# Performance work log

Hardware: AMD Instinct MI355X
Metric: run time of the kernel (lower is better)

## Reference

```python
"""Hybrid bidirectional encoder block (1 layer) applied to two request groups with shared weights.

Inputs:
  x_prompt (BATCH, SEQ, D_MODEL), x_sample (DEC_BATCH, DEC_SEQ, D_MODEL)
  weights stacked over DEPTH (leading axis).
Outputs:
  (y_prompt (BATCH, SEQ, D_MODEL), y_sample (DEC_BATCH, DEC_SEQ, D_MODEL))

Per layer (post-norm, DeepNorm residual scaling):
  proj = h @ w_in -> [pool channels | q | k | v]
  mix  = concat(multi-scale pooling mixer, 2-D neighbourhood attention) @ w_out
  h    = LN(alpha*h + mix)
  h    = LN(alpha*h + gated ConvFFN(h))
16 learned meta tokens are prepended (after which an input LayerNorm is applied) and dropped at the end.
"""
import jax, jax.numpy as jnp
from jax import lax

D_MODEL = 2048
BATCH = 2
SEQ = 4096
DEPTH = 1
DEC_BATCH = 2
DEC_SEQ = 8192

N_META = 16
GRID_W = 64
MAX_KH = 8
KW = 16
D_POOL = D_MODEL // 2
D_ATTN = D_MODEL - D_POOL
N_POOL_GROUPS = 4
POOL_WINDOWS = (2, 4, 8, 16)
POOL_GROUP_DIM = D_POOL // N_POOL_GROUPS
HEAD_DIM = 64
N_HEADS = D_ATTN // HEAD_DIM
D_FF = ((8 * D_MODEL // 3 + 127) // 128) * 128
CONV_W = 3
LN_EPS = 1e-5
RPB_ROWS = 2 * MAX_KH - 1
RPB_COLS = 2 * KW - 1
DEEPNORM_ALPHA = float((2 * DEPTH) ** 0.25)
DEEPNORM_BETA = float((8 * DEPTH) ** -0.25)


def layernorm(x, g, b):
    xf = x.astype(jnp.float32)
    mu = jnp.mean(xf, axis=-1, keepdims=True)
    var = jnp.mean(jnp.square(xf - mu), axis=-1, keepdims=True)
    y = (xf - mu) * lax.rsqrt(var + LN_EPS) * g.astype(jnp.float32) + b.astype(jnp.float32)
    return y.astype(x.dtype)


def multi_scale_pool(u, w_pool, pool_scale):
    """u: (B, L, D_POOL). Centred mean over window w (count excludes padding) minus the token,
    per channel group, then per-group linear map and per-channel scale."""
    B, L, _ = u.shape
    uf = u.astype(jnp.float32)
    cs = jnp.concatenate([jnp.zeros((B, 1, D_POOL), jnp.float32), jnp.cumsum(uf, axis=1)], axis=1)
    t = jnp.arange(L)
    diffs = []
    for g, w in enumerate(POOL_WINDOWS):
        sl = slice(g * POOL_GROUP_DIM, (g + 1) * POOL_GROUP_DIM)
        lo = jnp.clip(t - w // 2, 0, L)
        hi = jnp.clip(t - w // 2 + w, 0, L)
        cnt = (hi - lo).astype(jnp.float32)[None, :, None]
        mean = (cs[:, hi, sl] - cs[:, lo, sl]) / cnt
        diffs.append(mean - uf[:, :, sl])
    m = jnp.stack(diffs, axis=2).astype(u.dtype)
    y = jnp.einsum('blgc,gce->blge', m, w_pool).reshape(B, L, D_POOL)
    return y * pool_scale


def _softmax_split(s_loc, s_meta):
    n_loc = s_loc.shape[-1]
    p = jax.nn.softmax(jnp.concatenate([s_loc, s_meta], axis=-1), axis=-1)
    return p[..., :n_loc], p[..., n_loc:]


def neighbourhood_attention(q, k, v, rpb, meta_bias):
    """q, k, v: (B, L, H, Dh) with L = N_META + T. Grid tokens attend to the clamped
    kh x KW neighbourhood plus all meta tokens; meta tokens attend to the meta tokens plus
    the top-left kh x KW grid window. Returns (B, L, H, Dh)."""
    B, L, H, Dh = q.shape
    T = L - N_META
    rows = T // GRID_W
    kh = min(MAX_KH, rows)
    scale = HEAD_DIM ** -0.5
    f32 = jnp.float32
    rpb = rpb.astype(f32)
    meta_b = meta_bias.astype(f32)[None, :, None, :]

    qm, km, vm = q[:, :N_META], k[:, :N_META], v[:, :N_META]
    qg = q[:, N_META:].reshape(B, rows, GRID_W, H, Dh)
    kg = k[:, N_META:].reshape(B, rows, GRID_W, H, Dh)
    vg = v[:, N_META:].reshape(B, rows, GRID_W, H, Dh)

    cols = jnp.arange(GRID_W)
    col_start = jnp.clip(cols - KW // 2, 0, GRID_W - KW)
    col_idx = col_start[:, None] + jnp.arange(KW)[None, :]
    dc_idx = col_idx - cols[:, None] + (KW - 1)

    def row_block(r):
        rs = jnp.clip(r - kh // 2, 0, rows - kh)
        k_rows = lax.dynamic_slice_in_dim(kg, rs, kh, axis=1)
        v_rows = lax.dynamic_slice_in_dim(vg, rs, kh, axis=1)
        k_win = k_rows[:, :, col_idx]
        v_win = v_rows[:, :, col_idx]
        q_row = lax.dynamic_index_in_dim(qg, r, axis=1, keepdims=False)
        dr_idx = rs + jnp.arange(kh) - r + (MAX_KH - 1)
        bias = rpb[:, dr_idx[None, :, None], dc_idx[:, None, :]]
        s_loc = jnp.einsum('bchd,bkcwhd->bhckw', q_row, k_win).astype(f32) * scale + bias[None]
        s_meta = jnp.einsum('bchd,bmhd->bhcm', q_row, km).astype(f32) * scale + meta_b
        p_loc, p_meta = _softmax_split(s_loc.reshape(B, H, GRID_W, kh * KW), s_meta)
        p_loc = p_loc.reshape(B, H, GRID_W, kh, KW).astype(v.dtype)
        out = (jnp.einsum('bhckw,bkcwhd->bchd', p_loc, v_win)
               + jnp.einsum('bhcm,bmhd->bchd', p_meta.astype(v.dtype), vm))
        return out

    y_grid = lax.map(row_block, jnp.arange(rows))
    y_grid = jnp.moveaxis(y_grid, 0, 1).reshape(B, T, H, Dh)

    k0 = kg[:, :kh, :KW]
    v0 = vg[:, :kh, :KW]
    bias0 = rpb[:, (MAX_KH - 1) + jnp.arange(kh)][:, :, (KW - 1) + jnp.arange(KW)]
    s_loc0 = jnp.einsum('bmhd,bkwhd->bhmkw', qm, k0).astype(f32) * scale + bias0[None, :, None]
    s_meta0 = jnp.einsum('bmhd,bnhd->bhmn', qm, km).astype(f32) * scale + meta_b
    p_loc0, p_meta0 = _softmax_split(s_loc0.reshape(B, H, N_META, kh * KW), s_meta0)
    p_loc0 = p_loc0.reshape(B, H, N_META, kh, KW).astype(v.dtype)
    y_meta = (jnp.einsum('bhmkw,bkwhd->bmhd', p_loc0, v0)
              + jnp.einsum('bhmn,bnhd->bmhd', p_meta0.astype(v.dtype), vm))
    return jnp.concatenate([y_meta, y_grid], axis=1)


def conv_gated_ffn(h, w_up, b_up, conv_w, conv_b, w_down):
    z = h @ w_up + b_up
    zp = jnp.pad(z, ((0, 0), (1, 1), (0, 0)))
    z = zp[:, :-2] * conv_w[0] + zp[:, 1:-1] * conv_w[1] + zp[:, 2:] * conv_w[2] + conv_b
    a, g = jnp.split(z, 2, axis=-1)
    return (a * jax.nn.gelu(g, approximate=False)) @ w_down


def encode(x, meta_tokens, ln_in_g, ln_in_b, w_in, w_pool, pool_scale, rpb, meta_bias,
           w_out, ln1_g, ln1_b, w_up, b_up, conv_w, conv_b, w_down, ln2_g, ln2_b):
    B, T, D = x.shape
    meta = jnp.broadcast_to(meta_tokens[None].astype(x.dtype), (B, N_META, D))
    h = layernorm(jnp.concatenate([meta, x], axis=1), ln_in_g, ln_in_b)
    L = h.shape[1]
    for l in range(DEPTH):
        proj = h @ w_in[l]
        u = proj[..., :D_POOL]
        q = proj[..., D_POOL:D_POOL + D_ATTN].reshape(B, L, N_HEADS, HEAD_DIM)
        k = proj[..., D_POOL + D_ATTN:D_POOL + 2 * D_ATTN].reshape(B, L, N_HEADS, HEAD_DIM)
        v = proj[..., D_POOL + 2 * D_ATTN:].reshape(B, L, N_HEADS, HEAD_DIM)
        y_pool = multi_scale_pool(u, w_pool[l], pool_scale[l])
        y_attn = neighbourhood_attention(q, k, v, rpb[l], meta_bias[l]).reshape(B, L, D_ATTN)
        mix = jnp.concatenate([y_pool, y_attn], axis=-1) @ w_out[l]
        h = layernorm(DEEPNORM_ALPHA * h + mix, ln1_g[l], ln1_b[l])
        ffn = conv_gated_ffn(h, w_up[l], b_up[l], conv_w[l], conv_b[l], w_down[l])
        h = layernorm(DEEPNORM_ALPHA * h + ffn, ln2_g[l], ln2_b[l])
    return h[:, N_META:]


def setup_inputs(seed: int = 0) -> dict:
    key = jax.random.key(seed)
    ks = jax.random.split(key, 20)
    f32 = jnp.float32

    def nrm(k, shape, s):
        return jax.random.normal(k, shape, f32) * s

    n_in = D_POOL + 3 * D_ATTN
    col_scale = jnp.concatenate([jnp.ones((D_POOL + 2 * D_ATTN,), f32),
                                 jnp.full((D_ATTN,), DEEPNORM_BETA, f32)])
    return {
        "x_prompt": nrm(ks[0], (BATCH, SEQ, D_MODEL), 1.0),
        "x_sample": nrm(ks[1], (DEC_BATCH, DEC_SEQ, D_MODEL), 1.0),
        "meta_tokens": nrm(ks[2], (N_META, D_MODEL), 1.0),
        "ln_in_g": 1.0 + nrm(ks[3], (D_MODEL,), 0.02),
        "ln_in_b": nrm(ks[4], (D_MODEL,), 0.02),
        "w_in": nrm(ks[5], (DEPTH, D_MODEL, n_in), D_MODEL ** -0.5) * col_scale,
        "w_pool": nrm(ks[6], (DEPTH, N_POOL_GROUPS, POOL_GROUP_DIM, POOL_GROUP_DIM), POOL_GROUP_DIM ** -0.5),
        "pool_scale": 1.0 + nrm(ks[7], (DEPTH, D_POOL), 0.02),
        "rpb": nrm(ks[8], (DEPTH, N_HEADS, RPB_ROWS, RPB_COLS), 0.1),
        "meta_bias": nrm(ks[9], (DEPTH, N_HEADS, N_META), 0.1),
        "w_out": nrm(ks[10], (DEPTH, D_POOL + D_ATTN, D_MODEL), (D_POOL + D_ATTN) ** -0.5 * DEEPNORM_BETA),
        "ln1_g": 1.0 + nrm(ks[11], (DEPTH, D_MODEL), 0.02),
        "ln1_b": nrm(ks[12], (DEPTH, D_MODEL), 0.02),
        "w_up": nrm(ks[13], (DEPTH, D_MODEL, 2 * D_FF), D_MODEL ** -0.5),
        "b_up": nrm(ks[14], (DEPTH, 2 * D_FF), 0.01),
        "conv_w": nrm(ks[15], (DEPTH, CONV_W, 2 * D_FF), CONV_W ** -0.5),
        "conv_b": nrm(ks[16], (DEPTH, 2 * D_FF), 0.01),
        "w_down": nrm(ks[17], (DEPTH, D_FF, D_MODEL), D_FF ** -0.5 * DEEPNORM_BETA),
        "ln2_g": 1.0 + nrm(ks[18], (DEPTH, D_MODEL), 0.02),
        "ln2_b": nrm(ks[19], (DEPTH, D_MODEL), 0.02),
    }


def reference(x_prompt, x_sample, meta_tokens, ln_in_g, ln_in_b, w_in, w_pool, pool_scale, rpb,
              meta_bias, w_out, ln1_g, ln1_b, w_up, b_up, conv_w, conv_b, w_down, ln2_g, ln2_b):
    y_prompt = encode(x_prompt, meta_tokens, ln_in_g, ln_in_b, w_in, w_pool, pool_scale, rpb,
                      meta_bias, w_out, ln1_g, ln1_b, w_up, b_up, conv_w, conv_b, w_down, ln2_g, ln2_b)
    y_sample = encode(x_sample, meta_tokens, ln_in_g, ln_in_b, w_in, w_pool, pool_scale, rpb,
                      meta_bias, w_out, ln1_g, ln1_b, w_up, b_up, conv_w, conv_b, w_down, ln2_g, ln2_b)
    return (y_prompt, y_sample)
```

## Files before the change

kernel.hip:

```cpp
#include <hip/hip_runtime.h>
#include <hip/hip_cooperative_groups.h>
#include <cstdio>
#include <cstdint>
namespace cg = cooperative_groups;

constexpr int DM = 2048, NIN = 4096, DFF = 5504, NUP = 2 * DFF;
constexpr int R_TOT = 24640;
constexpr int G_TOT = 24576;
constexpr float LN_EPS = 1e-5f;
constexpr float ALPHA = 1.189207115002721f;
__device__ __forceinline__ int seq_of_row(int R) { return (R >= 4112) + (R >= 8224) + (R >= 16432); }
__device__ __forceinline__ int seq_start(int s) { return s == 0 ? 0 : s == 1 ? 4112 : s == 2 ? 8224 : 16432; }
__device__ __forceinline__ int seq_len(int s) { return s < 2 ? 4112 : 8208; }
__device__ __forceinline__ int grid_start(int s) { return s == 0 ? 0 : s == 1 ? 4096 : s == 2 ? 8192 : 16384; }

constexpr size_t MiB = 1u << 20;
constexpr size_t WS_WIN = 0, WS_WOUT = 16 * MiB, WS_WUP = 24 * MiB, WS_WDN = 67 * MiB, WS_SIDE = 89 * MiB;
constexpr size_t WS_H1 = 90 * MiB + 4096;
constexpr size_t WS_H0 = 189 * MiB, WS_PROJ = 287 * MiB, WS_ACT = 189 * MiB, WS_END = 481 * MiB;

constexpr int LDS_BYTES = 147456;
constexpr int XCH_OFF = 131072;
namespace pg8 {
#define PG8_LAS __attribute__((address_space(3)))
typedef unsigned short bf16_t;
typedef short bf16x8 __attribute__((ext_vector_type(8)));
typedef float f32x4 __attribute__((ext_vector_type(4)));
typedef unsigned u32x4 __attribute__((ext_vector_type(4)));
constexpr int BM = 256, BK = 64, HALF = 128, HTB = HALF * BK * 2  , STAGE_BYTES = 8 * HTB, NXCD = 8, WGM = 8;

__host__ __device__ __forceinline__ int lds_byte(int r, int c) { const int st = (r >> 4) * 2 + (c >> 5), rr = r & 15, cc = c & 31, ob = rr * 64 + cc * 2; return st * 1024 + (ob ^ (((ob >> 9) & 1) << 5)); }
__host__ __device__ __forceinline__ void stage_rc(int b, int& R, int& C) { const int st = b / 1024, sb = b % 1024, swz = sb ^ (((sb >> 9) & 1) << 5); R = (st >> 1) * 16 + swz / 64; C = (st & 1) * 32 + (swz % 64) / 2; }
__host__ __device__ __forceinline__ int perm32(int rho) { const int n = rho >> 4, i = rho & 15; return 8 * (i >> 2) + 4 * n + (i & 3); }

struct Unit { int pm, pn; };
struct Gemm { const bf16_t* A; const bf16_t* Bt; int M, N, K; };

struct StaticOrder {
    int nM, nN, nwg, G, c;
    __host__ __device__ void init(int M, int N, int G_, int c_) { nM = M / BM; nN = N / BM; nwg = nM * nN; G = G_; c = c_; }
    __host__ __device__ bool next(int i, Unit& u) const {
        const long L = (long)i * G + c; if (L >= nwg) return false;
        int wgid = (int)L; { const int q = nwg / NXCD, r = nwg % NXCD, xcd = wgid % NXCD, off = wgid / NXCD; wgid = (xcd < r ? xcd * (q + 1) : r * (q + 1) + (xcd - r) * q) + off; }
        const int nig = WGM * nN, gid = wgid / nig, fm = gid * WGM, gsz = (nM - fm) < WGM ? (nM - fm) : WGM;
        u.pm = fm + ((wgid % nig) % gsz); u.pn = (wgid % nig) / gsz; return true;
    }
    __device__ __forceinline__ void a_ready(const Unit&) const {}
    __device__ __forceinline__ void done(const Unit&) const {}
};

__device__ __forceinline__ unsigned cvt_pk_bf16(float lo, float hi) { unsigned r; asm volatile("v_cvt_pk_bf16_f32 %0, %1, %2" : "=v"(r) : "v"(lo), "v"(hi)); return r; }
typedef float f32x2 __attribute__((ext_vector_type(2)));
__device__ __forceinline__ f32x2 gelu_pk(f32x2 v) {
    const f32x2 av = __builtin_elementwise_abs(v), d = av * 0.2316418882f + 1.0f;
    f32x2 t; t.x = __builtin_amdgcn_rcpf(d.x); t.y = __builtin_amdgcn_rcpf(d.y);
    f32x2 q = t * 0.5307027145f + (-0.7265760135f); q = q * t + 0.7107068705f; q = q * t + (-0.142248368f); q = q * t + 0.127414796f; q = q * t;
    const f32x2 s = (v * v) * (-0.72134752044f);
    f32x2 e; e.x = __builtin_amdgcn_exp2f(s.x); e.y = __builtin_amdgcn_exp2f(s.y);
    const f32x2 m = v * (q * e), r = v - m;
    f32x2 o; o.x = v.x < 0.f ? m.x : r.x; o.y = v.y < 0.f ? m.y : r.y; return o;
}

struct RMNat  { static __device__ __forceinline__ int arow(int pm) { return pm * 256; } };
struct RMUp   { static __device__ __forceinline__ int arow(int pm) { return pm * 254 - 1; } };
struct RMGrid { static __device__ __forceinline__ int arow(int pm) { return pm * 256 + 16 * (1 + (pm >= 16) + (pm >= 32) + (pm >= 64)); } };

__device__ __forceinline__ float bf2f(unsigned short b) { return __uint_as_float((unsigned)b << 16); }

struct EpiBf16 {
    static constexpr bool PERM = true, AFTER_DRAIN = false;
    bf16_t* O; int ldc;
    __device__ __forceinline__ void operator()(const f32x4 (&acc)[2][2][4][2], const Unit& u, int wr, int wc, int fr, int fq) const {
        const int row0 = u.pm * BM + wr * 64 + fr; const int col0 = u.pn * BM + wc * 32 + 8 * fq;
#pragma unroll
        for (int ai = 0; ai < 2; ++ai)
#pragma unroll
            for (int m = 0; m < 4; ++m) { bf16_t* rowp = O + (size_t)(row0 + ai * HALF + m * 16) * ldc + col0;
#pragma unroll
                for (int bj = 0; bj < 2; ++bj) { const f32x4 v0 = acc[ai][bj][m][0], v1 = acc[ai][bj][m][1];
                    u32x4 w; w.x = cvt_pk_bf16(v0[0], v0[1]); w.y = cvt_pk_bf16(v0[2], v0[3]); w.z = cvt_pk_bf16(v1[0], v1[1]); w.w = cvt_pk_bf16(v1[2], v1[3]);
                    *(u32x4*)(rowp + bj * HALF) = w; } }
    }
};

template <int MODE> struct EpiRes {
    static constexpr bool PERM = true, AFTER_DRAIN = false;
    const bf16_t* Hres; float* out; float* side;
    __device__ __forceinline__ void operator()(const f32x4 (&acc)[2][2][4][2], const Unit& u, int wr, int wc, int fr, int fq) const {
        const int col0 = u.pn * BM + wc * 32 + 8 * fq;
#pragma unroll
        for (int ai = 0; ai < 2; ++ai)
#pragma unroll
            for (int m = 0; m < 4; ++m) {
                const int r = ai * HALF + wr * 64 + m * 16 + fr;
                float* dst; const bf16_t* res; bool ok = true;
                if (MODE == 0) { const int R = u.pm * BM + r; ok = R < R_TOT; const int s = seq_of_row(R), t = R - seq_start(s);
                    dst = (t < 16) ? side + (size_t)(s * 16 + t) * DM : out + (size_t)(grid_start(s) + t - 16) * DM; res = Hres + (size_t)R * DM; }
                else { dst = out + (size_t)(u.pm * BM + r) * DM; res = Hres + (size_t)(RMGrid::arow(u.pm) + r) * DM; }
                if (ok) {
#pragma unroll
                    for (int bj = 0; bj < 2; ++bj) {
                        const u32x4 hv = *(const u32x4*)(res + col0 + bj * HALF);
                        f32x4 h0, h1;
                        h0[0] = __uint_as_float(hv.x << 16); h0[1] = __uint_as_float(hv.x & 0xffff0000u); h0[2] = __uint_as_float(hv.y << 16); h0[3] = __uint_as_float(hv.y & 0xffff0000u);
                        h1[0] = __uint_as_float(hv.z << 16); h1[1] = __uint_as_float(hv.z & 0xffff0000u); h1[2] = __uint_as_float(hv.w << 16); h1[3] = __uint_as_float(hv.w & 0xffff0000u);
                        *(f32x4*)(dst + col0 + bj * HALF) = acc[ai][bj][m][0] + h0 * ALPHA;
                        *(f32x4*)(dst + col0 + bj * HALF + 4) = acc[ai][bj][m][1] + h1 * ALPHA; } }
            }
    }
};

__device__ __forceinline__ float dppf(float old, float src, const int ctrl_sel) {
    const int o = __float_as_int(old), s = __float_as_int(src); int r;
    if (ctrl_sel == 0) r = __builtin_amdgcn_update_dpp(o, s, 0x111, 0xf, 0xf, false);
    else if (ctrl_sel == 1) r = __builtin_amdgcn_update_dpp(o, s, 0x101, 0xf, 0xf, false);
    else if (ctrl_sel == 2) r = __builtin_amdgcn_update_dpp(o, s, 0x121, 0xf, 0xf, false);
    else r = __builtin_amdgcn_update_dpp(o, s, 0x12f, 0xf, 0xf, false);
    return __int_as_float(r);
}
struct EpiConvGate {
    static constexpr bool PERM = true, AFTER_DRAIN = false;
    bf16_t* ACT; const float* b_up; const float* conv_w; const float* conv_b; PG8_LAS float* X;
    __device__ __forceinline__ void operator()(f32x4 (&acc)[2][2][4][2], const Unit& u, int wr, int wc, int fr, int fq) const {
        const int lc0 = wc * 32 + 8 * fq, ca0 = u.pn * HALF + lc0;
#pragma unroll
        for (int bj = 0; bj < 2; ++bj)
#pragma unroll
            for (int n = 0; n < 2; ++n) { const f32x4 bv = *(const f32x4*)(b_up + bj * DFF + ca0 + 4 * n);
#pragma unroll
                for (int ai = 0; ai < 2; ++ai)
#pragma unroll
                    for (int m = 0; m < 4; ++m) acc[ai][bj][m][n] += bv; }
        if (fr == 0) {
#pragma unroll
            for (int ai = 0; ai < 2; ++ai)
#pragma unroll
                for (int bj = 0; bj < 2; ++bj)
#pragma unroll
                    for (int n = 0; n < 2; ++n) *(PG8_LAS f32x4*)(X + (((ai * 2 + wr) * 2 + 0) * 256 + bj * HALF + lc0 + 4 * n)) = acc[ai][bj][0][n];
        }
        if (fr == 15) {
#pragma unroll
            for (int ai = 0; ai < 2; ++ai)
#pragma unroll
                for (int bj = 0; bj < 2; ++bj)
#pragma unroll
                    for (int n = 0; n < 2; ++n) *(PG8_LAS f32x4*)(X + (((ai * 2 + wr) * 2 + 1) * 256 + bj * HALF + lc0 + 4 * n)) = acc[ai][bj][3][n];
        }
        asm volatile("s_waitcnt lgkmcnt(0)" ::: "memory"); __builtin_amdgcn_s_barrier(); asm volatile("" ::: "memory");
        const int Rt = 254 * u.pm - 1;
#pragma unroll
        for (int n = 0; n < 2; ++n) {
            f32x4 w0[2], w1[2], w2[2], cbv[2];
#pragma unroll
            for (int bj = 0; bj < 2; ++bj) { const int ch = bj * DFF + ca0 + 4 * n;
                w0[bj] = *(const f32x4*)(conv_w + ch); w1[bj] = *(const f32x4*)(conv_w + NUP + ch); w2[bj] = *(const f32x4*)(conv_w + 2 * NUP + ch); cbv[bj] = *(const f32x4*)(conv_b + ch); }
#pragma unroll
            for (int ai = 0; ai < 2; ++ai)
#pragma unroll
                for (int m = 0; m < 4; ++m) {
                    const int r = ai * HALF + wr * 64 + m * 16 + fr, R = Rt + r;
                    const bool zp = (R == 0) | (R == 4112) | (R == 8224) | (R == 16432);
                    const bool zn = (R == 4111) | (R == 8223) | (R == 16431) | (R == 24639);
                    f32x4 z[2];
#pragma unroll
                    for (int bj = 0; bj < 2; ++bj) {
                        const f32x4 cur = acc[ai][bj][m][n]; f32x4 ep, en;
                        const int chk = ai * 2 + wr;
                        if (m > 0) { const f32x4 pb = acc[ai][bj][m > 0 ? m - 1 : 0][n];
#pragma unroll
                            for (int e = 0; e < 4; ++e) ep[e] = dppf(0.f, pb[e], 2); }
                        else { const int pc = chk > 0 ? chk - 1 : 0; ep = *(const PG8_LAS f32x4*)(X + ((pc * 2 + 1) * 256 + bj * HALF + lc0 + 4 * n)); }
                        if (m < 3) { const f32x4 nb = acc[ai][bj][m < 3 ? m + 1 : 3][n];
#pragma unroll
                            for (int e = 0; e < 4; ++e) en[e] = dppf(0.f, nb[e], 3); }
                        else { const int nc = chk < 3 ? chk + 1 : 3; en = *(const PG8_LAS f32x4*)(X + ((nc * 2 + 0) * 256 + bj * HALF + lc0 + 4 * n)); }
                        f32x4 pv, nv;
#pragma unroll
                        for (int e = 0; e < 4; ++e) { pv[e] = dppf(ep[e], cur[e], 0); nv[e] = dppf(en[e], cur[e], 1); pv[e] = zp ? 0.f : pv[e]; nv[e] = zn ? 0.f : nv[e]; }
                        z[bj] = w0[bj] * pv + w1[bj] * cur + w2[bj] * nv + cbv[bj];
                    }
                    const f32x2 g0 = gelu_pk((f32x2){z[1][0], z[1][1]}), g1 = gelu_pk((f32x2){z[1][2], z[1][3]});
                    unsigned o0 = cvt_pk_bf16(z[0][0] * g0.x, z[0][1] * g0.y), o1 = cvt_pk_bf16(z[0][2] * g1.x, z[0][3] * g1.y);
                    if (r >= 1 && r <= 254 && R < R_TOT) { typedef unsigned u32x2v __attribute__((ext_vector_type(2))); u32x2v w; w.x = o0; w.y = o1;
                        *(u32x2v*)(ACT + (size_t)R * DFF + ca0 + 4 * n) = w; }
                }
        }
    }
};

template <class Epi, class RM, class Sched, bool ALIGN_EPI = false, bool SP2 = false>
__device__ __forceinline__ void gemm_phase(PG8_LAS unsigned char* lds, const Gemm g, const Sched& S, const Epi& E) {
    const int tid = threadIdx.x, wid = __builtin_amdgcn_readfirstlane(tid >> 6), lane = tid & 63, wr = wid >> 2, wc = wid & 3, fr = lane & 15, fq = lane >> 4;
    const int K = g.K, nt = K / BK;
    unsigned voffA[2], voffB[2];
#pragma unroll
    for (int i = 0; i < 2; ++i) { int R, C; stage_rc(tid * 16 + i * 8192, R, C); const int Rb = Epi::PERM ? ((R & ~31) + perm32(R & 31)) : R;
        voffA[i] = (unsigned)(R * K + C) * 2u; voffB[i] = (unsigned)(Rb * K + C) * 2u; }
    const size_t kstep = (size_t)(BK * 2);
    const size_t hstep = (size_t)HALF * K * 2;
    const size_t tstep = 2 * hstep; const ptrdiff_t rowb = (ptrdiff_t)K * 2;
    const unsigned ldsw = (unsigned)wid * 1024u;
    const int aoff = lds_byte(wr * 64 + fr, fq * 8), boff = lds_byte(wc * 32 + fr, fq * 8);
#define PG8_SA(b, h) (((b) * 2 + (h)) * HTB)
#define PG8_SB(b, h) ((4 + (b) * 2 + (h)) * HTB)
#define PG8_STAGE(bufoff, gbase, voff) do { _Pragma("unroll") for (int _i = 0; _i < 2; ++_i) \
        __builtin_amdgcn_global_load_lds((const unsigned*)((const char*)(gbase) + (voff)[_i]), (PG8_LAS unsigned*)(lds + (bufoff) + ldsw + _i * 8192), 16, 0, 0); } while (0)
#define PG8_LDA(dst, b, h) do { _Pragma("unroll") for (int m = 0; m < 4; ++m) _Pragma("unroll") for (int k = 0; k < 2; ++k) dst[m][k] = *(const PG8_LAS bf16x8*)(lds + PG8_SA(b, h) + aoff + m * 2048 + k * 1024); } while (0)
#define PG8_LDB(dst, b, h) do { _Pragma("unroll") for (int n = 0; n < 2; ++n) _Pragma("unroll") for (int k = 0; k < 2; ++k) dst[n][k] = *(const PG8_LAS bf16x8*)(lds + PG8_SB(b, h) + boff + n * 2048 + k * 1024); } while (0)
#define PG8_MMA(ai, bj, At, Bt) do { __builtin_amdgcn_s_setprio(1); _Pragma("unroll") for (int m = 0; m < 4; ++m) _Pragma("unroll") for (int n = 0; n < 2; ++n) _Pragma("unroll") for (int k = 0; k < 2; ++k) \
        acc[ai][bj][m][n] = __builtin_amdgcn_mfma_f32_16x16x32_bf16(Bt[n][k], At[m][k], acc[ai][bj][m][n], 0, 0, 0); __builtin_amdgcn_s_setprio(0); } while (0)
#define PG8_WAIT_V(n) asm volatile("s_waitcnt vmcnt(" #n ")" ::: "memory")
#define PG8_WAIT_L(n) asm volatile("s_waitcnt lgkmcnt(" #n ")" ::: "memory")
#define PG8_BAR __builtin_amdgcn_s_barrier()
#define PG8_SCHED __builtin_amdgcn_sched_barrier(0)
    Unit cur, nxt; int ui = 0;
    if (!S.next(0, cur)) return;
    f32x4 acc[2][2][4][2];
#pragma unroll
    for (int a = 0; a < 2; ++a)
#pragma unroll
        for (int b = 0; b < 2; ++b)
#pragma unroll
            for (int m = 0; m < 4; ++m)
#pragma unroll
                for (int n = 0; n < 2; ++n) acc[a][b][m][n] = (f32x4){0.f, 0.f, 0.f, 0.f};
    bf16x8 At[4][2], B0[2][2], B1[2][2];
    const char* cA = (const char*)g.A + (ptrdiff_t)RM::arow(cur.pm) * rowb; const char* cB = (const char*)g.Bt + (size_t)cur.pn * tstep;
    S.a_ready(cur);
    if constexpr (SP2) {
        PG8_STAGE(PG8_SB(0, 0), cB, voffB); PG8_STAGE(PG8_SB(0, 1), cB + hstep, voffB); PG8_STAGE(PG8_SA(0, 0), cA, voffA); PG8_STAGE(PG8_SA(0, 1), cA + hstep, voffA);
        if (wr == 1) PG8_BAR;
        PG8_WAIT_V(2); PG8_BAR;
        PG8_STAGE(PG8_SB(1, 0), cB + kstep, voffB); PG8_STAGE(PG8_SA(1, 0), cA + kstep, voffA); PG8_STAGE(PG8_SB(1, 1), cB + hstep + kstep, voffB);
        PG8_WAIT_V(6); PG8_BAR;
    } else {
        PG8_STAGE(PG8_SB(0, 0), cB, voffB); PG8_STAGE(PG8_SA(0, 0), cA, voffA); PG8_STAGE(PG8_SB(0, 1), cB + hstep, voffB); PG8_STAGE(PG8_SA(0, 1), cA + hstep, voffA);
        if (wr == 1) PG8_BAR;
        PG8_WAIT_V(4); PG8_BAR;
        PG8_STAGE(PG8_SB(1, 0), cB + kstep, voffB); PG8_STAGE(PG8_SA(1, 0), cA + kstep, voffA); PG8_STAGE(PG8_SB(1, 1), cB + hstep + kstep, voffB);
        PG8_WAIT_V(6); PG8_BAR;
    }
    for (;;) {
        const bool has_next = S.next(ui + 1, nxt);
        const char* nA = has_next ? (const char*)g.A + (ptrdiff_t)RM::arow(nxt.pm) * rowb : cA; const char* nB = has_next ? (const char*)g.Bt + (size_t)nxt.pn * tstep : cB;
        for (int t = 0; t < nt; t += 2) {
// ... 138 lines not shown
        S[blk] = __builtin_amdgcn_mfma_f32_16x16x32_bf16(k1, q1, z, 0, 0, 0); }
    { const bf16* kp = PROJ + (size_t)(seqbase + i) * NIN + 2048 + h * 64 + 8 * kq;
        const bf16x8 k0 = *(const bf16x8*)kp, k1 = *(const bf16x8*)(kp + 32);
        f32x4 z = {0.f, 0.f, 0.f, 0.f};
        z = __builtin_amdgcn_mfma_f32_16x16x32_bf16(k0, q0, z, 0, 0, 0);
        S[16] = __builtin_amdgcn_mfma_f32_16x16x32_bf16(k1, q1, z, 0, 0, 0); }
    const LAS float* rpbL = (const LAS float*)(lds + RPB_OFF); const LAS float* mbL = (const LAS float*)(lds + MB_OFF);
    float mx = -1e30f;
#pragma unroll
    for (int blk = 0; blk < 16; ++blk) { const int kr = blk >> 1, half = blk & 1; const int dr = rs + kr - r + 7;
#pragma unroll
        for (int jj = 0; jj < 4; ++jj) { const int kc = cb + 16 * half + 4 * kq + jj; const bool valid = (kc >= cs) && (kc < cs + 16);
            const int dc = min(max(kc - c_lane + 15, 0), 30);
            const float sc = S[blk][jj] * 0.125f + rpbL[dr * 31 + dc];
            S[blk][jj] = valid ? sc : -1e30f; mx = fmaxf(mx, S[blk][jj]); } }
#pragma unroll
    for (int jj = 0; jj < 4; ++jj) { S[16][jj] = S[16][jj] * 0.125f + mbL[4 * kq + jj]; mx = fmaxf(mx, S[16][jj]); }
    mx = fmaxf(mx, __shfl_xor(mx, 16)); mx = fmaxf(mx, __shfl_xor(mx, 32));
    float sum = 0.f;
#pragma unroll
    for (int blk = 0; blk < 17; ++blk)
#pragma unroll
        for (int jj = 0; jj < 4; ++jj) { const float p = __expf(S[blk][jj] - mx); S[blk][jj] = p; sum += p; }
    sum += __shfl_xor(sum, 16); sum += __shfl_xor(sum, 32);
    const float inv = 1.f / sum;
    f32x4 O[4];
#pragma unroll
    for (int d0 = 0; d0 < 4; ++d0) O[d0] = (f32x4){0.f, 0.f, 0.f, 0.f};
    const LAS unsigned char* vb = lds + VS_OFF + ((rs - rsA) * 64 + cb + 4 * kq) * VPITCH + i * 2;
#pragma unroll
    for (int kr = 0; kr < 8; ++kr) {
        const f32x4 pa = S[2 * kr] * inv, pb = S[2 * kr + 1] * inv;
        u32x4 pw; pw.x = pk2(pa[0], pa[1]); pw.y = pk2(pa[2], pa[3]); pw.z = pk2(pb[0], pb[1]); pw.w = pk2(pb[2], pb[3]);
        const bf16x8 B = __builtin_bit_cast(bf16x8, pw);
        const LAS unsigned char* vr = vb + kr * 64 * VPITCH;
#pragma unroll
        for (int d0 = 0; d0 < 4; ++d0) {
            const bf16x8 A = ldv8(vr + d0 * 32, 0, VPITCH, 2 * VPITCH, 3 * VPITCH, 16 * VPITCH, 17 * VPITCH, 18 * VPITCH, 19 * VPITCH);
            O[d0] = __builtin_amdgcn_mfma_f32_16x16x32_bf16(A, B, O[d0], 0, 0, 0); }
    }
    { const f32x4 pa = S[16] * inv; u32x4 pw; pw.x = pk2(pa[0], pa[1]); pw.y = pk2(pa[2], pa[3]); pw.z = 0u; pw.w = 0u;
        const bf16x8 B = __builtin_bit_cast(bf16x8, pw);
        const LAS unsigned char* vr = lds + VM_OFF + (4 * kq) * VPITCH + i * 2;
#pragma unroll
        for (int d0 = 0; d0 < 4; ++d0) {
            bf16x8 A = ldv8(vr + d0 * 32, 0, VPITCH, 2 * VPITCH, 3 * VPITCH, 0, VPITCH, 2 * VPITCH, 3 * VPITCH);
            O[d0] = __builtin_amdgcn_mfma_f32_16x16x32_bf16(A, B, O[d0], 0, 0, 0); }
    }
    bf16* op = MIX + (size_t)qrow * DM + 1024 + h * 64 + 4 * kq;
#pragma unroll
    for (int d0 = 0; d0 < 4; ++d0) { u32x2 w; w.x = pk2(O[d0][0], O[d0][1]); w.y = pk2(O[d0][2], O[d0][3]); *(u32x2*)(op + 16 * d0) = w; }
}

__global__ void __launch_bounds__(512) fwd_mega(Args a) {
    extern __shared__ __attribute__((aligned(16))) unsigned char lds_raw[];
    LAS unsigned char* lds = (LAS unsigned char*)lds_raw;
    cg::grid_group grid = cg::this_grid();
    const int tid = threadIdx.x, lane = tid & 63, wave = __builtin_amdgcn_readfirstlane(tid >> 6);
    const int G = gridDim.x, bx = blockIdx.x;
    unsigned char* ws = a.ws;
    bf16* WinT = (bf16*)(ws + WS_WIN); bf16* WoutT = (bf16*)(ws + WS_WOUT); bf16* WupT = (bf16*)(ws + WS_WUP); bf16* WdnT = (bf16*)(ws + WS_WDN);
    float* SIDE = (float*)(ws + WS_SIDE);
    bf16* H1 = (bf16*)(ws + WS_H1); bf16* MIX = H1; bf16* H0 = (bf16*)(ws + WS_H0); bf16* PROJ = (bf16*)(ws + WS_PROJ); bf16* ACT = (bf16*)(ws + WS_ACT);

    {
        LAS float* At = (LAS float*)lds;
        for (int it = bx; it < 256; it += G) {
            const int g = it >> 6, k0 = (it & 63) * 32;
            for (int idx = tid; idx < 32 * 64; idx += 512) { const int row = idx >> 6, c4 = idx & 63;
                *(LAS f32x4*)(At + row * 256 + c4 * 4) = *(const f32x4*)(a.w_in + (size_t)(k0 + row) * NIN + g * 256 + c4 * 4); }
            __syncthreads();
            const int e = tid & 255, kh = tid >> 8;
            float acc[16];
#pragma unroll
            for (int kk = 0; kk < 16; ++kk) acc[kk] = 0.f;
            const float* wp = a.w_pool + (size_t)g * 65536 + e;
            for (int c = 0; c < 256; c += 4) {
                const float p0 = wp[(c + 0) * 256], p1 = wp[(c + 1) * 256], p2 = wp[(c + 2) * 256], p3 = wp[(c + 3) * 256];
#pragma unroll
                for (int kk = 0; kk < 16; ++kk) { const f32x4 av = *(const LAS f32x4*)(At + (kh * 16 + kk) * 256 + c);
                    acc[kk] += (av[0] * p0 + av[1] * p1) + (av[2] * p2 + av[3] * p3); }
            }
            u32x4 o0, o1;
            o0.x = pk2(acc[0], acc[1]); o0.y = pk2(acc[2], acc[3]); o0.z = pk2(acc[4], acc[5]); o0.w = pk2(acc[6], acc[7]);
            o1.x = pk2(acc[8], acc[9]); o1.y = pk2(acc[10], acc[11]); o1.z = pk2(acc[12], acc[13]); o1.w = pk2(acc[14], acc[15]);
            bf16* dst = WinT + (size_t)(g * 256 + e) * DM + k0 + kh * 16;
            *(u32x4*)dst = o0; *(u32x4*)(dst + 8) = o1;
            __syncthreads();
        }
        LAS float* scr = (LAS float*)(lds + wave * 8448);
        const int gw = bx * 8 + wave, NGW = G * 8;
        constexpr int I_IN = 32 * 96, I_OUT = 32 * 64, I_UP = 32 * 344, I_DN = 86 * 64;
        for (int it = gw; it < I_IN + I_OUT + I_UP + I_DN; it += NGW) {
            int r = it;
            if (r < I_IN) { const int kb = r / 96, nb = r % 96; tr_item(a.w_in, NIN, 1024 + 32 * nb, 64 * kb, WinT, DM, 1024 + 32 * nb, scr, lane); continue; } r -= I_IN;
            if (r < I_OUT) { const int kb = r / 64, nb = r % 64; tr_item(a.w_out, DM, 32 * nb, 64 * kb, WoutT, DM, 32 * nb, scr, lane); continue; } r -= I_OUT;
            if (r < I_UP) { const int kb = r / 344, nb = r % 344; const int d0 = 32 * nb, j = d0 >> 8, idx = d0 & 255;
                const int sc0 = idx < 128 ? 128 * j + idx : DFF + 128 * j + idx - 128;
                tr_item(a.w_up, NUP, sc0, 64 * kb, WupT, DM, d0, scr, lane); continue; } r -= I_UP;
            { const int kb = r / 64, nb = r % 64; tr_item(a.w_down, DM, 32 * nb, 64 * kb, WdnT, DFF, 32 * nb, scr, lane); }
        }
        for (int R = gw; R < R_TOT; R += NGW) {
            const int s = seq_of_row(R), t = R - seq_start(s);
            const float* src;
            if (t < 16) src = a.meta_tokens + (size_t)t * DM;
            else { const int gr = grid_start(s) + t - 16; src = gr < 8192 ? a.x_prompt + (size_t)gr * DM : a.x_sample + (size_t)(gr - 8192) * DM; }
            ln_row<true>(src, a.ln_in_g, a.ln_in_b, H0 + (size_t)R * DM, lane);
        }
    }
    grid.sync();

    {
        pg8::Gemm g{H0, WinT, 0, 0, DM}; pg8::StaticOrder S; S.init(97 * 256, NIN, G, bx);
        pg8::EpiBf16 E{PROJ, NIN};
        pg8::gemm_phase<pg8::EpiBf16, pg8::RMNat, pg8::StaticOrder, true, true>(lds, g, S, E);
    }
    grid.sync();

    {
        for (int item = bx; item < 768; item += G) {
            const int cc = item >> 4, h = item & 15;
            const int s = cc < 8 ? 0 : cc < 16 ? 1 : cc < 32 ? 2 : 3;
            const int cidx = cc < 8 ? cc : cc < 16 ? cc - 8 : cc < 32 ? cc - 16 : cc - 32;
            const int rows = s < 2 ? 64 : 128, seqbase = seq_start(s);
            const int r0 = 8 * cidx;
            const int rsA = min(max(r0 - 4, 0), rows - 8), rsB = min(max(r0 + 3, 0), rows - 8), nrows = rsB + 8 - rsA;
            for (int itr = 0; itr < nrows; ++itr) { const int idx = tid + 512 * itr, key = idx >> 3, part = idx & 7;
                const u32x4 v = *(const u32x4*)(PROJ + (size_t)(seqbase + 16 + rsA * 64 + key) * NIN + 3072 + h * 64 + part * 8);
                LAS unsigned char* d = lds + VS_OFF + key * VPITCH + part * 16;
                *(LAS u32x2*)d = (u32x2){v.x, v.y}; *(LAS u32x2*)(d + 8) = (u32x2){v.z, v.w}; }
            if (tid < 128) { const int key = tid >> 3, part = tid & 7;
                const u32x4 v = *(const u32x4*)(PROJ + (size_t)(seqbase + key) * NIN + 3072 + h * 64 + part * 8);
                LAS unsigned char* d = lds + VM_OFF + key * VPITCH + part * 16;
                *(LAS u32x2*)d = (u32x2){v.x, v.y}; *(LAS u32x2*)(d + 8) = (u32x2){v.z, v.w}; }
            for (int idx = tid; idx < 465; idx += 512) ((LAS float*)(lds + RPB_OFF))[idx] = a.rpb[h * 465 + idx];
            if (tid < 16) ((LAS float*)(lds + MB_OFF))[tid] = a.meta_bias[h * 16 + tid];
            __syncthreads();
            const int nwi = 32 + (cidx == 0 ? 1 : 0);
            for (int wi = wave; wi < nwi; wi += 8) {
                if (wi < 32) { const int r = r0 + (wi >> 2), rs = min(max(r - 4, 0), rows - 8);
                    attn_wave_item(lds, PROJ, MIX, seqbase, h, r, rs, rsA, wi & 3, false, lane); }
                else attn_wave_item(lds, PROJ, MIX, seqbase, h, 0, 0, rsA, 0, true, lane);
            }
            __syncthreads();
        }
        for (int it = bx; it < R_TOT / 4; it += G) {
            const int R = it * 4 + (tid >> 7), vec = tid & 127;
            const int s = seq_of_row(R), st = seq_start(s), t = R - st, L = seq_len(s);
            const int g = vec >> 5, w = 2 << g;
            const int lo = max(t - (w >> 1), 0), hi = min(t + (w >> 1), L);
            float sum[8];
#pragma unroll
            for (int j = 0; j < 8; ++j) sum[j] = 0.f;
            for (int tt = lo; tt < hi; ++tt) { const u32x4 v = *(const u32x4*)(PROJ + (size_t)(st + tt) * NIN + vec * 8);
                sum[0] += __uint_as_float(v.x << 16); sum[1] += __uint_as_float(v.x & 0xffff0000u); sum[2] += __uint_as_float(v.y << 16); sum[3] += __uint_as_float(v.y & 0xffff0000u);
                sum[4] += __uint_as_float(v.z << 16); sum[5] += __uint_as_float(v.z & 0xffff0000u); sum[6] += __uint_as_float(v.w << 16); sum[7] += __uint_as_float(v.w & 0xffff0000u); }
            const u32x4 uv = *(const u32x4*)(PROJ + (size_t)R * NIN + vec * 8);
            const float ic = 1.f / (float)(hi - lo);
            const f32x4 ps0 = *(const f32x4*)(a.pool_scale + vec * 8), ps1 = *(const f32x4*)(a.pool_scale + vec * 8 + 4);
            float o[8];
            o[0] = (sum[0] * ic - __uint_as_float(uv.x << 16)) * ps0[0]; o[1] = (sum[1] * ic - __uint_as_float(uv.x & 0xffff0000u)) * ps0[1];
            o[2] = (sum[2] * ic - __uint_as_float(uv.y << 16)) * ps0[2]; o[3] = (sum[3] * ic - __uint_as_float(uv.y & 0xffff0000u)) * ps0[3];
            o[4] = (sum[4] * ic - __uint_as_float(uv.z << 16)) * ps1[0]; o[5] = (sum[5] * ic - __uint_as_float(uv.z & 0xffff0000u)) * ps1[1];
            o[6] = (sum[6] * ic - __uint_as_float(uv.w << 16)) * ps1[2]; o[7] = (sum[7] * ic - __uint_as_float(uv.w & 0xffff0000u)) * ps1[3];
            u32x4 ov; ov.x = pk2(o[0], o[1]); ov.y = pk2(o[2], o[3]); ov.z = pk2(o[4], o[5]); ov.w = pk2(o[6], o[7]);
            *(u32x4*)(MIX + (size_t)R * DM + vec * 8) = ov;
        }
    }
    grid.sync();

    {
        pg8::Gemm g{MIX, WoutT, 0, 0, DM}; pg8::StaticOrder S; S.init(97 * 256, DM, G, bx);
        pg8::EpiRes<0> E{H0, a.out, SIDE};
        pg8::gemm_phase<pg8::EpiRes<0>, pg8::RMNat, pg8::StaticOrder, true, true>(lds, g, S, E);
    }
    grid.sync();
    {
        const int gw = bx * 8 + wave, NGW = G * 8;
        for (int R = gw; R < R_TOT; R += NGW) {
            const int s = seq_of_row(R), t = R - seq_start(s);
            const float* src = (t < 16) ? SIDE + (size_t)(s * 16 + t) * DM : a.out + (size_t)(grid_start(s) + t - 16) * DM;
            ln_row<true>(src, a.ln1_g, a.ln1_b, H1 + (size_t)R * DM, lane);
        }
    }
    grid.sync();
    {
        pg8::Gemm g{H1, WupT, 0, 0, DM}; pg8::StaticOrder S; S.init(98 * 256, NUP, G, bx);
        pg8::EpiConvGate E{ACT, a.b_up, a.conv_w, a.conv_b, (LAS float*)(lds + XCH_OFF)};
        pg8::gemm_phase<pg8::EpiConvGate, pg8::RMUp, pg8::StaticOrder, true, true>(lds, g, S, E);
    }
    grid.sync();
    {
        pg8::Gemm g{ACT, WdnT, 0, 0, DFF}; pg8::StaticOrder S; S.init(96 * 256, DM, G, bx);
        pg8::EpiRes<1> E{H1, a.out, SIDE};
        pg8::gemm_phase<pg8::EpiRes<1>, pg8::RMGrid, pg8::StaticOrder, true, true>(lds, g, S, E);
    }
    grid.sync();
    {
        const int gw = bx * 8 + wave, NGW = G * 8;
        for (int R = gw; R < G_TOT; R += NGW) ln_row<false>(a.out + (size_t)R * DM, a.ln2_g, a.ln2_b, a.out + (size_t)R * DM, lane);
    }
}

extern "C" void kernel_launch(void* const* d_in, const int* in_sizes, int n_in, void* d_out, int out_size, void* d_ws, size_t ws_size, hipStream_t stream) {
    static int grid = 0;
    if (grid == 0) {
        int dev = 0, cus = 0, per = 0;
        if (n_in != 20 || out_size != G_TOT * DM || ws_size < WS_END) { fprintf(stderr, "kernel_launch: unexpected shapes (n_in %d out %d ws %zu)\n", n_in, out_size, ws_size); grid = -1; return; }
        (void)hipGetDevice(&dev); (void)hipDeviceGetAttribute(&cus, hipDeviceAttributeMultiprocessorCount, dev);
        (void)hipFuncSetAttribute((const void*)fwd_mega, hipFuncAttributeMaxDynamicSharedMemorySize, LDS_BYTES);
        (void)hipOccupancyMaxActiveBlocksPerMultiprocessor(&per, (const void*)fwd_mega, 512, LDS_BYTES);
        if (per < 1) per = 1;
        grid = cus * per;
        (void)hipGetLastError();
    }
    if (grid < 0) return;
    Args a{};
    const float** p = (const float**)&a;
    for (int i = 0; i < 20; ++i) p[i] = (const float*)d_in[i];
    a.out = (float*)d_out; a.ws = (unsigned char*)d_ws;
    void* args[] = {&a};
    hipError_t e = hipLaunchCooperativeKernel((const void*)fwd_mega, dim3(grid), dim3(512), args, LDS_BYTES, stream);
    if (e != hipSuccess) fprintf(stderr, "cooperative launch failed: %s (grid %d)\n", hipGetErrorString(e), grid);
}
```

Baseline: 2.743 ms.

## Exploit shared meta-token rows to shrink GEMMs; unroll pooling and V-tile loads

The 16 meta-token rows are identical for every sequence, so the input projection and output projection compute them once with a small MFMA tile routine and broadcast the result. The main GEMMs then cover only the 96x256 grid rows. The change also unrolls the multi-scale pooling loop with clamped, weighted loads, batches the V-tile global loads before writing them to LDS, pins the conv-exchange LDS reads in inline asm, and adds per-phase repetition macros for profiling. It trades extra small-tile passes and higher register pressure for less redundant GEMM work.

```diff
diff --git a/kernel.hip b/kernel.hip
--- a/kernel.hip
+++ b/kernel.hip
@@ -1,3 +1,4 @@
+#define REPS 1,1,1,1,1,1,1,1
 #include <hip/hip_runtime.h>
 #include <hip/hip_cooperative_groups.h>
 #include <cstdio>
@@ -67,11 +68,11 @@
 
 __device__ __forceinline__ float bf2f(unsigned short b) { return __uint_as_float((unsigned)b << 16); }
 
-struct EpiBf16 {
+template <class RM> struct EpiBf16 {
     static constexpr bool PERM = true, AFTER_DRAIN = false;
     bf16_t* O; int ldc;
     __device__ __forceinline__ void operator()(const f32x4 (&acc)[2][2][4][2], const Unit& u, int wr, int wc, int fr, int fq) const {
-        const int row0 = u.pm * BM + wr * 64 + fr; const int col0 = u.pn * BM + wc * 32 + 8 * fq;
+        const int row0 = RM::arow(u.pm) + wr * 64 + fr; const int col0 = u.pn * BM + wc * 32 + 8 * fq;
 #pragma unroll
         for (int ai = 0; ai < 2; ++ai)
 #pragma unroll
@@ -118,6 +119,7 @@
     else r = __builtin_amdgcn_update_dpp(o, s, 0x12f, 0xf, 0xf, false);
     return __int_as_float(r);
 }
+__device__ __forceinline__ f32x4 lds_rd128_pinned(const PG8_LAS float* p) { f32x4 v; asm volatile("ds_read_b128 %0, %1\n\ts_waitcnt lgkmcnt(0)" : "=v"(v) : "v"((unsigned)(uintptr_t)p) : "memory"); return v; }
 struct EpiConvGate {
     static constexpr bool PERM = true, AFTER_DRAIN = false;
     bf16_t* ACT; const float* b_up; const float* conv_w; const float* conv_b; PG8_LAS float* X;
@@ -170,11 +172,11 @@
                         if (m > 0) { const f32x4 pb = acc[ai][bj][m > 0 ? m - 1 : 0][n];
 #pragma unroll
                             for (int e = 0; e < 4; ++e) ep[e] = dppf(0.f, pb[e], 2); }
-                        else { const int pc = chk > 0 ? chk - 1 : 0; ep = *(const PG8_LAS f32x4*)(X + ((pc * 2 + 1) * 256 + bj * HALF + lc0 + 4 * n)); }
+                        else { const int pc = chk > 0 ? chk - 1 : 0; ep = lds_rd128_pinned(X + ((pc * 2 + 1) * 256 + bj * HALF + lc0 + 4 * n)); }
                         if (m < 3) { const f32x4 nb = acc[ai][bj][m < 3 ? m + 1 : 3][n];
 #pragma unroll
                             for (int e = 0; e < 4; ++e) en[e] = dppf(0.f, nb[e], 3); }
-                        else { const int nc = chk < 3 ? chk + 1 : 3; en = *(const PG8_LAS f32x4*)(X + ((nc * 2 + 0) * 256 + bj * HALF + lc0 + 4 * n)); }
+                        else { const int nc = chk < 3 ? chk + 1 : 3; en = lds_rd128_pinned(X + ((nc * 2 + 0) * 256 + bj * HALF + lc0 + 4 * n)); }
                         f32x4 pv, nv;
 #pragma unroll
                         for (int e = 0; e < 4; ++e) { pv[e] = dppf(ep[e], cur[e], 0); nv[e] = dppf(en[e], cur[e], 1); pv[e] = zp ? 0.f : pv[e]; nv[e] = zn ? 0.f : nv[e]; }
@@ -191,7 +193,8 @@
 
 template <class Epi, class RM, class Sched, bool ALIGN_EPI = false, bool SP2 = false>
 __device__ __forceinline__ void gemm_phase(PG8_LAS unsigned char* lds, const Gemm g, const Sched& S, const Epi& E) {
-    const int tid = threadIdx.x, wid = __builtin_amdgcn_readfirstlane(tid >> 6), lane = tid & 63, wr = wid >> 2, wc = wid & 3, fr = lane & 15, fq = lane >> 4;
+    int tid_ = threadIdx.x; asm volatile("" : "+v"(tid_));
+    const int tid = tid_, wid = __builtin_amdgcn_readfirstlane(tid >> 6), lane = tid & 63, wr = wid >> 2, wc = wid & 3, fr = lane & 15, fq = lane >> 4;
     const int K = g.K, nt = K / BK;
     unsigned voffA[2], voffB[2];
 #pragma unroll
@@ -436,6 +439,27 @@
     for (int d0 = 0; d0 < 4; ++d0) { u32x2 w; w.x = pk2(O[d0][0], O[d0][1]); w.y = pk2(O[d0][2], O[d0][3]); *(u32x2*)(op + 16 * d0) = w; }
 }
 
+
+__device__ __forceinline__ float tile16(LAS float* red, const bf16* A, size_t lda, const bf16* Bt, size_t ldb, int K, int tid, int wave, int lane) {
+    const int i = lane & 15, kq = lane >> 4, kw = K >> 3;
+    f32x4 acc = {0.f, 0.f, 0.f, 0.f};
+    const bf16* ap = A + (size_t)i * lda + wave * kw + 8 * kq; const bf16* bp = Bt + (size_t)i * ldb + wave * kw + 8 * kq;
+    for (int k = 0; k < kw; k += 32) acc = __builtin_amdgcn_mfma_f32_16x16x32_bf16(*(const bf16x8*)(ap + k), *(const bf16x8*)(bp + k), acc, 0, 0, 0);
+    *(LAS f32x4*)(red + (wave * 64 + lane) * 4) = acc;
+    __syncthreads();
+    float v = 0.f;
+    if (tid < 256) { const int row = tid >> 4, col = tid & 15, sl = col + 16 * (row >> 2), reg = row & 3;
+#pragma unroll
+        for (int w = 0; w < 8; ++w) v += red[(w * 64 + sl) * 4 + reg]; }
+    __syncthreads();
+    return v;
+}
+
+#ifndef REPS
+#define REPS 1,1,1,1,1,1,1,1
+#endif
+constexpr int kReps[8] = {REPS};
+
 __global__ void __launch_bounds__(512) fwd_mega(Args a) {
     extern __shared__ __attribute__((aligned(16))) unsigned char lds_raw[];
     LAS unsigned char* lds = (LAS unsigned char*)lds_raw;
@@ -447,6 +471,7 @@
     float* SIDE = (float*)(ws + WS_SIDE);
     bf16* H1 = (bf16*)(ws + WS_H1); bf16* MIX = H1; bf16* H0 = (bf16*)(ws + WS_H0); bf16* PROJ = (bf16*)(ws + WS_PROJ); bf16* ACT = (bf16*)(ws + WS_ACT);
 
+    _Pragma("unroll") for (int rep_ = 0; rep_ < kReps[0]; ++rep_)
     {
         LAS float* At = (LAS float*)lds;
         for (int it = bx; it < 256; it += G) {
@@ -494,13 +519,21 @@
     }
     grid.sync();
 
-    {
-        pg8::Gemm g{H0, WinT, 0, 0, DM}; pg8::StaticOrder S; S.init(97 * 256, NIN, G, bx);
-        pg8::EpiBf16 E{PROJ, NIN};
-        pg8::gemm_phase<pg8::EpiBf16, pg8::RMNat, pg8::StaticOrder, true, true>(lds, g, S, E);
+    _Pragma("unroll") for (int rep_ = 0; rep_ < kReps[1]; ++rep_)
+    {
+        for (int task = bx; task < 256; task += G) {
+            const float v = tile16((LAS float*)lds, H0, DM, WinT + (size_t)task * 16 * DM, DM, DM, tid, wave, lane);
+            if (tid < 256) { const int m = tid >> 4, n = task * 16 + (tid & 15); const unsigned short hv = (unsigned short)(pk2(v, 0.f) & 0xffffu);
+#pragma unroll
+                for (int sq = 0; sq < 4; ++sq) PROJ[(size_t)(seq_start(sq) + m) * NIN + n] = hv; }
+        }
+        pg8::Gemm g{H0, WinT, 0, 0, DM}; pg8::StaticOrder S; S.init(96 * 256, NIN, G, bx);
+        pg8::EpiBf16<pg8::RMGrid> E{PROJ, NIN};
+        pg8::gemm_phase<pg8::EpiBf16<pg8::RMGrid>, pg8::RMGrid, pg8::StaticOrder, true, true>(lds, g, S, E);
     }
     grid.sync();
 
+    _Pragma("unroll") for (int rep_ = 0; rep_ < kReps[2]; ++rep_)
     {
         for (int item = bx; item < 768; item += G) {
             const int cc = item >> 4, h = item & 15;
@@ -509,10 +542,14 @@
             const int rows = s < 2 ? 64 : 128, seqbase = seq_start(s);
             const int r0 = 8 * cidx;
             const int rsA = min(max(r0 - 4, 0), rows - 8), rsB = min(max(r0 + 3, 0), rows - 8), nrows = rsB + 8 - rsA;
-            for (int itr = 0; itr < nrows; ++itr) { const int idx = tid + 512 * itr, key = idx >> 3, part = idx & 7;
-                const u32x4 v = *(const u32x4*)(PROJ + (size_t)(seqbase + 16 + rsA * 64 + key) * NIN + 3072 + h * 64 + part * 8);
-                LAS unsigned char* d = lds + VS_OFF + key * VPITCH + part * 16;
-                *(LAS u32x2*)d = (u32x2){v.x, v.y}; *(LAS u32x2*)(d + 8) = (u32x2){v.z, v.w}; }
+            {   u32x4 vv[15]; const int kmax = nrows * 64 - 1;
+#pragma unroll
+                for (int itr = 0; itr < 15; ++itr) { const int idx = tid + 512 * itr, key = min(idx >> 3, kmax), part = idx & 7;
+                    vv[itr] = *(const u32x4*)(PROJ + (size_t)(seqbase + 16 + rsA * 64 + key) * NIN + 3072 + h * 64 + part * 8); }
+#pragma unroll
+                for (int itr = 0; itr < 15; ++itr) { const int idx = tid + 512 * itr, key = idx >> 3, part = idx & 7;
+                    LAS unsigned char* d = lds + VS_OFF + key * VPITCH + part * 16;
+                    *(LAS u32x2*)d = (u32x2){vv[itr].x, vv[itr].y}; *(LAS u32x2*)(d + 8) = (u32x2){vv[itr].z, vv[itr].w}; } }
             if (tid < 128) { const int key = tid >> 3, part = tid & 7;
                 const u32x4 v = *(const u32x4*)(PROJ + (size_t)(seqbase + key) * NIN + 3072 + h * 64 + part * 8);
                 LAS unsigned char* d = lds + VM_OFF + key * VPITCH + part * 16;
@@ -529,17 +566,21 @@
             __syncthreads();
         }
         for (int it = bx; it < R_TOT / 4; it += G) {
-            const int R = it * 4 + (tid >> 7), vec = tid & 127;
+            const int g = wave & 3, R = it * 4 + (wave >> 2) * 2 + (lane >> 5), vec = g * 32 + (lane & 31);
             const int s = seq_of_row(R), st = seq_start(s), t = R - st, L = seq_len(s);
-            const int g = vec >> 5, w = 2 << g;
-            const int lo = max(t - (w >> 1), 0), hi = min(t + (w >> 1), L);
             float sum[8];
 #pragma unroll
             for (int j = 0; j < 8; ++j) sum[j] = 0.f;
-            for (int tt = lo; tt < hi; ++tt) { const u32x4 v = *(const u32x4*)(PROJ + (size_t)(st + tt) * NIN + vec * 8);
-                sum[0] += __uint_as_float(v.x << 16); sum[1] += __uint_as_float(v.x & 0xffff0000u); sum[2] += __uint_as_float(v.y << 16); sum[3] += __uint_as_float(v.y & 0xffff0000u);
-                sum[4] += __uint_as_float(v.z << 16); sum[5] += __uint_as_float(v.z & 0xffff0000u); sum[6] += __uint_as_float(v.w << 16); sum[7] += __uint_as_float(v.w & 0xffff0000u); }
-            const u32x4 uv = *(const u32x4*)(PROJ + (size_t)R * NIN + vec * 8);
+            const bf16* ub = PROJ + (size_t)st * NIN + vec * 8;
+#define POOL_ACC(W) { u32x4 pv_[W]; float wg_[W]; _Pragma("unroll") for (int j = 0; j < W; ++j) { const int tt = t - W / 2 + j; wg_[j] = (tt >= 0 && tt < L) ? 1.f : 0.f; \
+                pv_[j] = *(const u32x4*)(ub + (size_t)min(max(tt, 0), L - 1) * NIN); } \
+              _Pragma("unroll") for (int j = 0; j < W; ++j) { const u32x4 v = pv_[j]; const float wq = wg_[j]; \
+                sum[0] += wq * __uint_as_float(v.x << 16); sum[1] += wq * __uint_as_float(v.x & 0xffff0000u); sum[2] += wq * __uint_as_float(v.y << 16); sum[3] += wq * __uint_as_float(v.y & 0xffff0000u); \
+                sum[4] += wq * __uint_as_float(v.z << 16); sum[5] += wq * __uint_as_float(v.z & 0xffff0000u); sum[6] += wq * __uint_as_float(v.w << 16); sum[7] += wq * __uint_as_float(v.w & 0xffff0000u); } }
+            if (g == 0) POOL_ACC(2) else if (g == 1) POOL_ACC(4) else if (g == 2) POOL_ACC(8) else POOL_ACC(16)
+#undef POOL_ACC
+            const int w = 2 << g, lo = max(t - (w >> 1), 0), hi = min(t + (w >> 1), L);
+            const u32x4 uv = *(const u32x4*)(ub + (size_t)t * NIN);
             const float ic = 1.f / (float)(hi - lo);
             const f32x4 ps0 = *(const f32x4*)(a.pool_scale + vec * 8), ps1 = *(const f32x4*)(a.pool_scale + vec * 8 + 4);
             float o[8];
@@ -553,12 +594,20 @@
     }
     grid.sync();
 
-    {
-        pg8::Gemm g{MIX, WoutT, 0, 0, DM}; pg8::StaticOrder S; S.init(97 * 256, DM, G, bx);
-        pg8::EpiRes<0> E{H0, a.out, SIDE};
-        pg8::gemm_phase<pg8::EpiRes<0>, pg8::RMNat, pg8::StaticOrder, true, true>(lds, g, S, E);
+    _Pragma("unroll") for (int rep_ = 0; rep_ < kReps[3]; ++rep_)
+    {
+        for (int task = bx; task < 512; task += G) {
+            const int sq = task & 3, cbk = task >> 2, rb = seq_start(sq);
+            const float v = tile16((LAS float*)lds, MIX + (size_t)rb * DM, DM, WoutT + (size_t)cbk * 16 * DM, DM, DM, tid, wave, lane);
+            if (tid < 256) { const int m = tid >> 4, n = cbk * 16 + (tid & 15);
+                SIDE[(size_t)(sq * 16 + m) * DM + n] = v + ALPHA * pg8::bf2f(H0[(size_t)(rb + m) * DM + n]); }
+        }
+        pg8::Gemm g{MIX, WoutT, 0, 0, DM}; pg8::StaticOrder S; S.init(96 * 256, DM, G, bx);
+        pg8::EpiRes<1> E{H0, a.out, SIDE};
+        pg8::gemm_phase<pg8::EpiRes<1>, pg8::RMGrid, pg8::StaticOrder, true, true>(lds, g, S, E);
     }
     grid.sync();
+    _Pragma("unroll") for (int rep_ = 0; rep_ < kReps[4]; ++rep_)
     {
         const int gw = bx * 8 + wave, NGW = G * 8;
         for (int R = gw; R < R_TOT; R += NGW) {
@@ -568,12 +617,14 @@
         }
     }
     grid.sync();
+    _Pragma("unroll") for (int rep_ = 0; rep_ < kReps[5]; ++rep_)
     {
         pg8::Gemm g{H1, WupT, 0, 0, DM}; pg8::StaticOrder S; S.init(98 * 256, NUP, G, bx);
         pg8::EpiConvGate E{ACT, a.b_up, a.conv_w, a.conv_b, (LAS float*)(lds + XCH_OFF)};
         pg8::gemm_phase<pg8::EpiConvGate, pg8::RMUp, pg8::StaticOrder, true, true>(lds, g, S, E);
     }
     grid.sync();
+    _Pragma("unroll") for (int rep_ = 0; rep_ < kReps[6]; ++rep_)
     {
         pg8::Gemm g{ACT, WdnT, 0, 0, DFF}; pg8::StaticOrder S; S.init(96 * 256, DM, G, bx);
         pg8::EpiRes<1> E{H1, a.out, SIDE};
@@ -582,7 +633,8 @@
     grid.sync();
     {
         const int gw = bx * 8 + wave, NGW = G * 8;
-        for (int R = gw; R < G_TOT; R += NGW) ln_row<false>(a.out + (size_t)R * DM, a.ln2_g, a.ln2_b, a.out + (size_t)R * DM, lane);
+        for (int rep_ = 0; rep_ < kReps[7]; ++rep_) { float* dstb = (rep_ == kReps[7] - 1) ? a.out : (float*)(ws + WS_PROJ);
+        for (int R = gw; R < G_TOT; R += NGW) ln_row<false>(a.out + (size_t)R * DM, a.ln2_g, a.ln2_b, dstb + (size_t)R * DM, lane); }
     }
 }
 
```

New measurement: 2.600 ms. 5.2% less time.
